# Kernel optimization log

Measured on AMD Instinct MI355X. Metric: run time of the kernel, lower is better.

Reference implementation:

```python
import jax, jax.numpy as jnp
from jax import lax
import numpy as np

D_MODEL = 1024
BATCH = 8
SEQ = 2048
DEPTH = 2

GRID_W = 64
CTX_LEN = 256
N_EVEN = (DEPTH + 1) // 2
N_ODD = DEPTH // 2

MLA_HEADS = 8
MLA_Q_RANK = 384
MLA_KV_RANK = 256
MLA_NOPE = 64
MLA_ROPE = 32
MLA_V = 64
MLA_QK = MLA_NOPE + MLA_ROPE
GQA_HEADS = 8
GQA_KV_HEADS = 2
GQA_DIM = 64
EVEN_SPLITS = (MLA_Q_RANK, MLA_KV_RANK, MLA_ROPE, GQA_HEADS * GQA_DIM,
               GQA_KV_HEADS * GQA_DIM, GQA_KV_HEADS * GQA_DIM)
EVEN_IN = sum(EVEN_SPLITS)
EVEN_MIX = MLA_HEADS * MLA_V + GQA_HEADS * GQA_DIM
MLSTM_HEADS = 8
MLSTM_QK = 64
MLSTM_V = 128
MLSTM_CONV = 3
MLSTM_CHUNK = 64
ODD_SPLITS = (2 * MLSTM_HEADS * MLSTM_QK, MLSTM_HEADS * MLSTM_V, MLSTM_HEADS * MLSTM_V, 4 * MLSTM_HEADS)
ODD_IN = sum(ODD_SPLITS)
D_FF = 2816
FFN_CONV = 3

Q_BLOCK = 128
ROPE_THETA = 10000.0
EPS = 1e-6


def rmsnorm(x, g):
    xf = x.astype(jnp.float32)
    y = xf * lax.rsqrt(jnp.mean(xf * xf, axis=-1, keepdims=True) + EPS)
    return (y * g.astype(jnp.float32)).astype(x.dtype)


def modulate(h, shift, scale):
    return h * (1 + scale) + shift


def split_cols(p, sizes):
    return jnp.split(p, np.cumsum(sizes)[:-1].tolist(), axis=-1)


def dwconv(x, w, b):
    width, T = w.shape[0], x.shape[1]
    left = (width - 1) // 2
    xp = jnp.pad(x, ((0, 0), (left, width - 1 - left), (0, 0)))
    return sum(xp[:, j:j + T] * w[j] for j in range(width)) + b


def axial_rope_tables(n_tokens, rot_dim):
    rows = n_tokens // GRID_W
    row = jnp.repeat(jnp.arange(rows), GRID_W).astype(jnp.float32)
    col = jnp.tile(jnp.arange(GRID_W), rows).astype(jnp.float32)
    n_freq = rot_dim // 4
    inv = ROPE_THETA ** (-jnp.arange(n_freq, dtype=jnp.float32) / n_freq)
    a_r, a_c = row[:, None] * inv, col[:, None] * inv
    ang = jnp.concatenate([a_r, a_r, a_c, a_c], axis=-1)
    return jnp.cos(ang), jnp.sin(ang)


def apply_rope(x, cos, sin):
    a1, a2, b1, b2 = jnp.split(x, 4, axis=-1)
    rot = jnp.concatenate([-a2, a1, -b2, b1], axis=-1)
    shape = (1, x.shape[1]) + (1,) * (x.ndim - 3) + (x.shape[-1],)
    return x * cos.reshape(shape).astype(x.dtype) + rot * sin.reshape(shape).astype(x.dtype)


def attend(q, k, v):
    B, T, G, R, dk = q.shape
    nb = T // Q_BLOCK
    scale = dk ** -0.5
    qb = jnp.moveaxis(q.reshape(B, nb, Q_BLOCK, G, R, dk), 1, 0)

    def block(qi):
        s = jnp.einsum('bqgrd,bsgd->bgrqs', qi, k).astype(jnp.float32) * scale
        p = jax.nn.softmax(s, axis=-1).astype(v.dtype)
        return jnp.einsum('bgrqs,bsgd->bqgrd', p, v)

    out = lax.map(block, qb)
    return jnp.moveaxis(out, 0, 1).reshape(B, T, G, R, v.shape[-1])


def mla_q(cq, g_qa, w_qb, g_q, rope):
    B, T, _ = cq.shape
    q = jnp.dot(rmsnorm(cq, g_qa), w_qb).reshape(B, T, MLA_HEADS, MLA_QK)
    q = rmsnorm(q, g_q)
    if rope is not None:
        q = jnp.concatenate([q[..., :MLA_NOPE], apply_rope(q[..., MLA_NOPE:], *rope)], axis=-1)
    return q[:, :, :, None, :]


def mla_kv(ckv, k_rope, g_kva, w_kvb, g_k, rope):
    B, T, _ = ckv.shape
    kv = jnp.dot(rmsnorm(ckv, g_kva), w_kvb).reshape(B, T, MLA_HEADS, MLA_NOPE + MLA_V)
    k_nope, v = kv[..., :MLA_NOPE], kv[..., MLA_NOPE:]
    k_pe = jnp.broadcast_to(k_rope[:, :, None, :], (B, T, MLA_HEADS, MLA_ROPE))
    k = rmsnorm(jnp.concatenate([k_nope, k_pe], axis=-1), g_k)
    if rope is not None:
        k = jnp.concatenate([k[..., :MLA_NOPE], apply_rope(k[..., MLA_NOPE:], *rope)], axis=-1)
    return k, v


def gqa_q(q, g_q, rope):
    B, T, _ = q.shape
    q = rmsnorm(q.reshape(B, T, GQA_HEADS, GQA_DIM), g_q)
    if rope is not None:
        q = apply_rope(q, *rope)
    return q.reshape(B, T, GQA_KV_HEADS, GQA_HEADS // GQA_KV_HEADS, GQA_DIM)


def gqa_kv(k, v, g_k, rope):
    B, T, _ = k.shape
    k = rmsnorm(k.reshape(B, T, GQA_KV_HEADS, GQA_DIM), g_k)
    if rope is not None:
        k = apply_rope(k, *rope)
    return k, v.reshape(B, T, GQA_KV_HEADS, GQA_DIM)


def even_mixer(h_lat, h_ctx, w_in, g_qa, w_qb, g_kva, w_kvb, g_mq, g_mk, g_gq, g_gk, w_out,
               rope_mla, rope_gqa, need_ctx_out):
    cq_l, ckv_l, kr_l, gq_l, gk_l, gv_l = split_cols(jnp.dot(h_lat, w_in), EVEN_SPLITS)
    cq_c, ckv_c, kr_c, gq_c, gk_c, gv_c = split_cols(jnp.dot(h_ctx, w_in), EVEN_SPLITS)
    ka_c, va_c = mla_kv(ckv_c, kr_c, g_kva, w_kvb, g_mk, None)
    ka_l, va_l = mla_kv(ckv_l, kr_l, g_kva, w_kvb, g_mk, rope_mla)
    kb_c, vb_c = gqa_kv(gk_c, gv_c, g_gk, None)
    kb_l, vb_l = gqa_kv(gk_l, gv_l, g_gk, rope_gqa)
    ka, va = jnp.concatenate([ka_c, ka_l], axis=1), jnp.concatenate([va_c, va_l], axis=1)
    kb, vb = jnp.concatenate([kb_c, kb_l], axis=1), jnp.concatenate([vb_c, vb_l], axis=1)

    def merge(o_a, o_b):
        B, T = o_a.shape[:2]
        return jnp.dot(jnp.concatenate([o_a.reshape(B, T, -1), o_b.reshape(B, T, -1)], axis=-1), w_out)

    out_lat = merge(attend(mla_q(cq_l, g_qa, w_qb, g_mq, rope_mla), ka, va),
                    attend(gqa_q(gq_l, g_gq, rope_gqa), kb, vb))
    out_ctx = None
    if need_ctx_out:
        out_ctx = merge(attend(mla_q(cq_c, g_qa, w_qb, g_mq, None), ka_c, va_c),
                        attend(gqa_q(gq_c, g_gq, None), kb_c, vb_c))
    return out_lat, out_ctx


def mlstm_inputs(h, w_in, conv_w, conv_b, gate_b):
    B, T, _ = h.shape
    qk, v, o, g = split_cols(jnp.dot(h, w_in), ODD_SPLITS)
    q, k = jnp.split(jax.nn.silu(dwconv(qk, conv_w, conv_b)), 2, axis=-1)

    def heads(t, d):
        return jnp.swapaxes(t.reshape(B, T, MLSTM_HEADS, d), 1, 2).astype(jnp.float32)

    g = (g + gate_b).astype(jnp.float32).reshape(B, T, 4, MLSTM_HEADS)
    g = jnp.transpose(g, (2, 0, 3, 1))
    gates = (g[0], jax.nn.log_sigmoid(g[1]), g[2], jax.nn.log_sigmoid(g[3]))
    return heads(q, MLSTM_QK), heads(k, MLSTM_QK) * MLSTM_QK ** -0.5, heads(v, MLSTM_V), o, gates


def mlstm_state_update(state, k, v, log_i, b):
    C, n, m = state
    b_last = b[..., -1]
    a = b_last[..., None] - b + log_i
    m_new = jnp.maximum(b_last + m, jnp.max(a, axis=-1))
    decay = jnp.exp(b_last + m - m_new)
    w = jnp.exp(a - m_new[..., None])
    C_new = decay[..., None, None] * C + jnp.einsum('bhs,bhsv,bhsd->bhvd', w, v, k)
    n_new = decay[..., None] * n + jnp.einsum('bhs,bhsd->bhd', w, k)
    return (C_new, n_new, m_new)


def mlstm_chunkwise(q, k, v, log_i, log_f, state0):
    B, H, T, dk = q.shape
    dv = v.shape[-1]
    L = MLSTM_CHUNK
    nc = T // L
    lower = jnp.tril(jnp.ones((L, L), dtype=bool))

    def chunks(t):
        return jnp.moveaxis(t.reshape((B, H, nc, L) + t.shape[3:]), 2, 0)

    def step(state, inp):
        C, n, m = state
        qc, kc, vc, ic, fc = inp
        b = jnp.cumsum(fc, axis=-1)
        logw = jnp.where(lower, b[..., :, None] - b[..., None, :] + ic[..., None, :], -jnp.inf)
        log_inter = b + m[..., None]
        m_t = jnp.maximum(log_inter, jnp.max(logw, axis=-1))
        w_inter = jnp.exp(log_inter - m_t)
        s = jnp.einsum('bhtd,bhsd->bhts', qc, kc) * jnp.exp(logw - m_t[..., None])
        num = w_inter[..., None] * jnp.einsum('bhvd,bhtd->bhtv', C, qc) + jnp.einsum('bhts,bhsv->bhtv', s, vc)
        den = w_inter * jnp.einsum('bhd,bhtd->bht', n, qc) + jnp.sum(s, axis=-1)
        h = num / jnp.maximum(jnp.abs(den), jnp.exp(-m_t))[..., None]
        return mlstm_state_update(state, kc, vc, ic, b), h

    state, h = lax.scan(step, state0, (chunks(q), chunks(k), chunks(v), chunks(log_i), chunks(log_f)))
    return jnp.moveaxis(h, 0, 2).reshape(B, H, T, dv), state


def mlstm_direction(q_l, k_l, v_l, li_l, lf_l, q_c, k_c, v_c, li_c, lf_c, need_ctx_out):
    B, H = q_l.shape[:2]
    state0 = (jnp.zeros((B, H, MLSTM_V, MLSTM_QK), jnp.float32),
              jnp.zeros((B, H, MLSTM_QK), jnp.float32),
              jnp.zeros((B, H), jnp.float32))
    if need_ctx_out:
        h_c, state_c = mlstm_chunkwise(q_c, k_c, v_c, li_c, lf_c, state0)
    else:
        h_c = None
        state_c = mlstm_state_update(state0, k_c, v_c, li_c, jnp.cumsum(lf_c, axis=-1))
    h_l, _ = mlstm_chunkwise(q_l, k_l, v_l, li_l, lf_l, state_c)
    return h_l, h_c


def odd_mixer(h_lat, h_ctx, w_in, conv_w, conv_b, gate_b, out_g, w_out, need_ctx_out):
    q_l, k_l, v_l, o_l, g_l = mlstm_inputs(h_lat, w_in, conv_w, conv_b, gate_b)
    q_c, k_c, v_c, o_c, g_c = mlstm_inputs(h_ctx, w_in, conv_w, conv_b, gate_b)

    def rev(t):
        return jnp.flip(t, axis=2)

    hf_l, hf_c = mlstm_direction(q_l, k_l, v_l, g_l[0], g_l[1], q_c, k_c, v_c, g_c[0], g_c[1], need_ctx_out)
    hb_l, hb_c = mlstm_direction(rev(q_l), rev(k_l), rev(v_l), rev(g_l[2]), rev(g_l[3]),
                                 rev(q_c), rev(k_c), rev(v_c), rev(g_c[2]), rev(g_c[3]), need_ctx_out)

    def readout(hf, hb, o):
        h = jnp.swapaxes(hf + rev(hb), 1, 2)
        B, T = h.shape[:2]
        h = rmsnorm(h, out_g).reshape(B, T, -1).astype(o.dtype)
        return jnp.dot(h * jax.nn.sigmoid(o), w_out)

    out_lat = readout(hf_l, hb_l, o_l)
    out_ctx = readout(hf_c, hb_c, o_c) if need_ctx_out else None
    return out_lat, out_ctx


def conv_ffn(h, w_up, conv_w, conv_b, w_down):
    gate, val = jnp.split(jnp.dot(h, w_up), 2, axis=-1)
    return jnp.dot(jax.nn.silu(dwconv(gate, conv_w, conv_b)) * val, w_down)


def setup_inputs(seed: int = 0) -> dict:
    key = jax.random.key(seed)
    keys = jax.random.split(key, 40)
    counter = iter(range(40))
    D = D_MODEL

    def nrm(shape, scale):
        return jax.random.normal(keys[next(counter)], shape, jnp.float32) * scale

    def gain(shape):
        return 1.0 + nrm(shape, 0.05)
# ... rest of the reference not shown
```

## Files before the change

kernel.hip:

```cpp
#include <hip/hip_runtime.h>
#include <hip/hip_cooperative_groups.h>
#include <cstdio>
namespace cg = cooperative_groups;

typedef unsigned short bf16_t;
using bf16x8 = __attribute__((ext_vector_type(8))) short;
using f32x16 = __attribute__((ext_vector_type(16))) float;
using f32x4 = __attribute__((ext_vector_type(4))) float;
#define DI __device__ __forceinline__
#define MFMA(a, b, c) __builtin_amdgcn_mfma_f32_32x32x16_bf16((a), (b), (c), 0, 0, 0)
#define MFMA16(a, b, c) __builtin_amdgcn_mfma_f32_16x16x32_bf16((a), (b), (c), 0, 0, 0)
#define LDS_BARRIER() do { asm volatile("s_waitcnt lgkmcnt(0)" ::: "memory"); __builtin_amdgcn_s_barrier(); asm volatile("" ::: "memory"); } while (0)
#define TID ((int)(threadIdx.x & 255))
#define HBI ((int)(threadIdx.x >> 8))

constexpr float EPSF = 1e-6f;
constexpr float LOG2E = 1.4426950408889634f;
constexpr int NTHREADS = 512;
constexpr int HB_SMEM = 73728;
constexpr int SMEM_ALL = 2 * HB_SMEM;
constexpr int GP = 72;
constexpr int CP = 132;
constexpr int ROWSS_OFF = 67584;

// ... 318 lines not shown
#pragma unroll
    for (int q = 0; q < 9; ++q) red[((w * 2 + hl) * 9 + q) * 32 + cl] = acc[q];
    __syncthreads();
    float* MOD = (float*)(p.ws + OFF_MOD);
    for (int i = tid; i < 288; i += 256) {
        int q = i >> 5, ln = i & 31;
        float sacc = 0.f;
#pragma unroll
        for (int u = 0; u < 8; ++u) sacc += red[(u * 9 + q) * 32 + ln];
        sacc += p.ada_b[l * 6144 + n0 + ln];
        MOD[(size_t)(l * 9 + q) * 6144 + n0 + ln] = sacc;
    }
    __syncthreads();
}

DI void sincos_d(double x, float& s, float& c) {
    const double TWO_PI = 6.283185307179586476925;
    double t = x / TWO_PI;
    t -= rint(t);
    double y = t * TWO_PI, y2 = y * y;
    double sv = y, cv = 1.0, ts = y, tc = 1.0;
#pragma unroll 1
    for (int k = 1; k <= 14; ++k) {
        tc *= -y2 / (double)((2 * k - 1) * (2 * k));
        ts *= -y2 / (double)((2 * k) * (2 * k + 1));
        cv += tc; sv += ts;
    }
    s = (float)sv; c = (float)cv;
}

DI void rope_tables(const Params& p) {
    float* TG = (float*)(p.ws + OFF_TABG);
    float* TM = (float*)(p.ws + OFF_TABM);
    for (int i = TID; i < 1024; i += 256) {
        int v = i >> 4, f = i & 15;
        float inv = exp2f(-(float)f / 16.f * 13.287712379549449f);
        float ang = (float)v * inv, s, c;
        sincos_d((double)ang, s, c);
        TG[i] = c; TG[1024 + i] = s;
    }
    for (int i = TID; i < 512; i += 256) {
        int v = i >> 3, f = i & 7;
        float inv = exp2f(-(float)f / 8.f * 13.287712379549449f);
        float ang = (float)v * inv, s, c;
        sincos_d((double)ang, s, c);
        TM[i] = c; TM[512 + i] = s;
    }
}

constexpr int NW = 10;
constexpr int N_WT0 = 8 * 12 + 3 * 8 + 2 * 8 + 8 * 8 + 8 * 44 + 22 * 8;
constexpr int N_WT1 = 8 * 44 + 22 * 8 + 8 * 26 + 8 * 8;
constexpr int N_MOD = 384;
constexpr int N_P0 = N_MOD + N_WT0;
static_assert(N_P0 % 2 == 0 && N_MOD % 2 == 0 && N_WT1 % 2 == 0, "items are dealt to half-block pairs");

DI void wtile_item(const Params& p, int t, char* smem) {
    int wi = 0;
    int cnt[NW] = {8 * 12, 3 * 8, 2 * 8, 8 * 8, 8 * 44, 22 * 8, 8 * 44, 22 * 8, 8 * 26, 8 * 8};
#pragma unroll
    for (int i = 0; i < NW - 1; ++i) { if (wi == i && t >= cnt[i]) { t -= cnt[i]; wi = i + 1; } }
    const float* src; const float* g = nullptr; bf16_t* dst; int K, Nsrc, ntn, mode;
    switch (wi) {
        case 0: src = p.att_w_in; dst = (bf16_t*)(p.ws + OFF_WT_IN0); K = 1024; Nsrc = 1440; ntn = 12; mode = 1; break;
        case 1: src = p.mla_w_qb; g = p.mla_qa_g; dst = (bf16_t*)(p.ws + OFF_WT_QB); K = 384; Nsrc = 768; ntn = 8; mode = 2; break;
        case 2: src = p.mla_w_kvb; g = p.mla_kva_g; dst = (bf16_t*)(p.ws + OFF_WT_KVB); K = 256; Nsrc = 1024; ntn = 8; mode = 0; break;
        case 3: src = p.att_w_out; dst = (bf16_t*)(p.ws + OFF_WT_OUT0); K = 1024; Nsrc = 1024; ntn = 8; mode = 0; break;
        case 4: src = p.ffn_w_up; dst = (bf16_t*)(p.ws + OFF_WT_UP0); K = 1024; Nsrc = 5632; ntn = 44; mode = 3; break;
        case 5: src = p.ffn_w_down; dst = (bf16_t*)(p.ws + OFF_WT_DOWN0); K = 2816; Nsrc = 1024; ntn = 8; mode = 0; break;
        case 6: src = p.ffn_w_up + 1024ull * 5632; dst = (bf16_t*)(p.ws + OFF_WT_UP1); K = 1024; Nsrc = 5632; ntn = 44; mode = 3; break;
        case 7: src = p.ffn_w_down + 2816ull * 1024; dst = (bf16_t*)(p.ws + OFF_WT_DOWN1); K = 2816; Nsrc = 1024; ntn = 8; mode = 0; break;
        case 8: src = p.ml_w_in; dst = (bf16_t*)(p.ws + OFF_WT_IN1); K = 1024; Nsrc = 3104; ntn = 26; mode = 0; break;
        default: src = p.ml_w_out; dst = (bf16_t*)(p.ws + OFF_WT_OUT1); K = 1024; Nsrc = 1024; ntn = 8; mode = 0; break;
    }
    const int tn = t % ntn, tk = t / ntn;
    wtile(src, Nsrc, g, dst, K, tk * 128, tn, mode, smem);
}

DI void phase0(const Params& p, char* smem_all) {
    char* smem = smem_all + HBI * HB_SMEM;
    if (blockIdx.x == gridDim.x - 1) {
        if (HBI == 0) rope_tables(p);
        else { for (int i = TID; i < 512; i += 256) ((uint4*)(p.ws + OFF_ZROW))[i] = make_uint4(0, 0, 0, 0); }
    }
    for (int it0 = blockIdx.x * 2; it0 < N_P0; it0 += gridDim.x * 2) {
        const int item = it0 + HBI;
        if (item < N_MOD) mod_item(p, item, smem);
        else wtile_item(p, item - N_MOD, smem);
    }
}
DI void convert_l1_weights(const Params& p, char* smem_all) {
    char* smem = smem_all + HBI * HB_SMEM;
    const int G = gridDim.x, first = G > 64 ? 64 : 0, nfree = G - first;
    if ((int)blockIdx.x < first) return;
    for (int it0 = ((int)blockIdx.x - first) * 2; it0 < N_WT1; it0 += nfree * 2) wtile_item(p, N_WT0 + it0 + HBI, smem);
}

DI void norm_row_ptrs(int row, const float* srcLat, const float* srcCtx, const float* mod, int shift_idx, const float*& src, const float*& sh) {
    int mb;
    if (row < 16384) { src = srcLat + (size_t)row * 1024; mb = row >> 11; }
    else { src = srcCtx + (size_t)(row - 16384) * 1024; mb = 8; }
    sh = mod + (size_t)mb * 6144 + shift_idx * 1024;
}
DI void norm_row_finish(const float4 (&v)[4], float ss, const float* g, const float* sh, bf16_t* dst, int lane) {
#pragma unroll
    for (int o = 32; o >= 1; o >>= 1) ss += __shfl_xor(ss, o);
    const float rstd = rsqrtf(ss * (1.f / 1024.f) + EPSF);
    const float* sc = sh + 1024;
#pragma unroll
    for (int j = 0; j < 4; ++j) {
        const int c = j * 256 + lane * 4;
        const float4 gv = *(const float4*)(g + c), shv = *(const float4*)(sh + c), scv = *(const float4*)(sc + c);
        const float o0 = v[j].x * rstd * gv.x * (1.f + scv.x) + shv.x;
        const float o1 = v[j].y * rstd * gv.y * (1.f + scv.y) + shv.y;
        const float o2 = v[j].z * rstd * gv.z * (1.f + scv.z) + shv.z;
        const float o3 = v[j].w * rstd * gv.w * (1.f + scv.w) + shv.w;
        uint2 o; o.x = pack2(o0, o1); o.y = pack2(o2, o3);
        *(uint2*)(dst + c) = o;
    }
}
DI void phase_norm(const Params& p, const float* srcLat, const float* srcCtx, const float* g, const float* mod, int shift_idx, int nrows) {
    const int lane = threadIdx.x & 63, w = threadIdx.x >> 6;
    bf16_t* H = (bf16_t*)(p.ws + OFF_H);
    for (int row = (blockIdx.x * 8 + w) * 2; row < nrows; row += gridDim.x * 16) {
        const float *srcA, *shA, *srcB, *shB;
        norm_row_ptrs(row, srcLat, srcCtx, mod, shift_idx, srcA, shA);
        norm_row_ptrs(row + 1, srcLat, srcCtx, mod, shift_idx, srcB, shB);
        float4 va[4], vb[4];
        float sa = 0.f, sb = 0.f;
#pragma unroll
        for (int j = 0; j < 4; ++j) { va[j] = *(const float4*)(srcA + j * 256 + lane * 4); vb[j] = *(const float4*)(srcB + j * 256 + lane * 4); }
#pragma unroll
        for (int j = 0; j < 4; ++j) { sa += va[j].x * va[j].x + va[j].y * va[j].y + va[j].z * va[j].z + va[j].w * va[j].w; sb += vb[j].x * vb[j].x + vb[j].y * vb[j].y + vb[j].z * vb[j].z + vb[j].w * vb[j].w; }
        norm_row_finish(va, sa, g, shA, H + (size_t)row * 1024, lane);
        norm_row_finish(vb, sb, g, shB, H + (size_t)(row + 1) * 1024, lane);
    }
}

template <int Q>
DI void rope_apply(float* v, const float* tab, int rw, int cl) {
#pragma unroll
    for (int f = 0; f < Q; ++f) {
        float cr = tab[rw * Q + f], sr = tab[64 * Q + rw * Q + f], cc = tab[cl * Q + f], sc = tab[64 * Q + cl * Q + f];
        float a1 = v[f], a2 = v[Q + f], b1 = v[2 * Q + f], b2 = v[3 * Q + f];
        v[f] = a1 * cr - a2 * sr; v[Q + f] = a2 * cr + a1 * sr;
        v[2 * Q + f] = b1 * cc - b2 * sc; v[3 * Q + f] = b2 * cc + b1 * sc;
    }
}

// ... 19 lines not shown
                bf16_t* dst;
                if (nt < 4) dst = (bf16_t*)(p.ws + OFF_QG) + ((size_t)(b * 2304 + s0 + row) * 8 + nt * 2 + half) * 64;
                else dst = (bf16_t*)(p.ws + OFF_KG) + ((size_t)(b * 2304 + s0 + row) * 2 + half) * 64;
                const int t = t0 + row;
#pragma unroll 1
                for (int hh = 0; hh < 2; ++hh) {
                    float v[32];
#pragma unroll
                    for (int i = 0; i < 8; ++i) { float4 f = cp[hh * 8 + i]; const float4 gv = *(const float4*)(g + hh * 32 + 4 * i);
                        v[4 * i] = f.x * rstd * gv.x; v[4 * i + 1] = f.y * rstd * gv.y; v[4 * i + 2] = f.z * rstd * gv.z; v[4 * i + 3] = f.w * rstd * gv.w; }
                    if (lat) {
                        const int pos = hh ? (t & 63) : (t >> 6);
#pragma unroll
                        for (int f = 0; f < 16; ++f) {
                            const float c_ = TG[pos * 16 + f], s_ = TG[1024 + pos * 16 + f];
                            const float x1 = v[f], x2 = v[16 + f];
                            v[f] = x1 * c_ - x2 * s_; v[16 + f] = x2 * c_ + x1 * s_;
                        }
                    }
#pragma unroll
                    for (int i = 0; i < 32; ++i) v[i] *= osc;
#pragma unroll
                    for (int i = 0; i < 4; ++i) *(uint4*)(dst + hh * 32 + i * 8) = pack8(v + i * 8);
                }
            } else if (nt == 5) {
                const int dall = tid & 127, ch0 = (tid >> 7) * 8;
                bf16_t* dst = (bf16_t*)(p.ws + OFF_VGT) + ((size_t)(b * 2 + (dall >> 6)) * 64 + (dall & 63)) * 2304 + s0;
#pragma unroll 2
                for (int ch = 0; ch < 8; ++ch) {
                    float v[8];
#pragma unroll
                    for (int i = 0; i < 8; ++i) v[i] = Cs[((ch0 + ch) * 8 + i) * CP + dall];
                    *(uint4*)(dst + (ch0 + ch) * 8) = pack8(v);
                }
            } else if (nt < 9) {
                epi_store_bf16(Cs, (bf16_t*)(p.ws + OFF_CQ) + (size_t)m0 * 384 + (nt - 6) * 128, 384, tid);
            } else if (nt < 11) {
                epi_store_bf16(Cs, (bf16_t*)(p.ws + OFF_CKV) + (size_t)m0 * 256 + (nt - 9) * 128, 256, tid);
            } else {
                const int row = tid >> 1, half = tid & 1;
                float* dst = (float*)(p.ws + OFF_KR) + (size_t)(m0 + row) * 32 + half * 16;
                const float4* cp = (const float4*)(Cs + row * CP + half * 16);
#pragma unroll
                for (int i = 0; i < 4; ++i) ((float4*)dst)[i] = cp[i];
            }
        };
        const int r0 = g_row(0), r1 = g_row(1), r2 = g_row(2), r3 = g_row(3);
        const bf16_t* Ab = H + (size_t)mt2 * 256 * 1024;
        const bf16_t* Bb = W + (size_t)nt2 * 256 * 1024;
        gemm256(p.ws, Ab + (size_t)r0 * 1024 + g_chunk(r0) * 8, Ab + (size_t)r1 * 1024 + g_chunk(r1) * 8, Ab + (size_t)r2 * 1024 + g_chunk(r2) * 8, Ab + (size_t)r3 * 1024 + g_chunk(r3) * 8,
                Bb + (size_t)b_perm(r0) * 1024 + g_chunk(r0) * 8, Bb + (size_t)b_perm(r1) * 1024 + g_chunk(r1) * 8, Bb + (size_t)b_perm(r2) * 1024 + g_chunk(r2) * 8, Bb + (size_t)b_perm(r3) * 1024 + g_chunk(r3) * 8,
                1024, smem_all, epi);
    }
}

DI void phase_mla_up(const Params& p, char* smem_all) {
    char* smem = smem_all + HBI * HB_SMEM;
    const float* TM = (const float*)(p.ws + OFF_TABM);
    for (int id0 = blockIdx.x * 2; id0 < 144 * 16; id0 += gridDim.x * 2) {
        const int id = id0 + HBI;
        const int nt = (id / 144) & 7, isKV = (id / 144) >> 3, mt = id % 144, m0 = mt * 128;
        int b, t0; bool lat; row_info(m0, b, t0, lat);
        const int s0 = lat ? 256 + t0 : t0;
        if (!isKV) {
            const bf16_t* A = (const bf16_t*)(p.ws + OFF_CQ);
#undef AROW
#define AROW(o_) (A + (size_t)(m0 + (TID >> 3) + (o_)) * 384)
            auto epi = [&](const float* Cs, const float* rowss) {
                const int tid = TID, row = tid >> 1, part = tid & 1;
                const float r1 = rsqrtf(rowss[row] * (1.f / 384.f) + EPSF);
                float v[48];
                const float4* cp = (const float4*)(Cs + row * CP + part * 48);
                float ss = 0.f;
#pragma unroll
                for (int i = 0; i < 12; ++i) { float4 f = cp[i]; v[4 * i] = f.x * r1; v[4 * i + 1] = f.y * r1; v[4 * i + 2] = f.z * r1; v[4 * i + 3] = f.w * r1; }
#pragma unroll
                for (int i = 0; i < 48; ++i) ss += v[i] * v[i];
                ss += __shfl_xor(ss, 1);
                const float r2 = rsqrtf(ss * (1.f / 96.f) + EPSF);
                const float* g = p.mla_q_g + part * 48;
#pragma unroll
                for (int i = 0; i < 48; ++i) v[i] = v[i] * r2 * g[i];
                if (lat && part == 1) { int t = t0 + row; rope_apply<8>(v + 16, TM, t >> 6, t & 63); }
                const float sc = 0.10206207261596575f * LOG2E;
#pragma unroll
                for (int i = 0; i < 48; ++i) v[i] *= sc;
                bf16_t* dst = (bf16_t*)(p.ws + OFF_QM) + ((size_t)(b * 2304 + s0 + row) * 8 + nt) * 96 + part * 48;
#pragma unroll
                for (int i = 0; i < 6; ++i) *(uint4*)(dst + i * 8) = pack8(v + i * 8);
            };
            gemm_tile<true, false>(AROW(0), AROW(32), AROW(64), AROW(96), 0u, 0u, 0u, 0u, (const bf16_t*)(p.ws + OFF_WT_QB) + (size_t)nt * 128 * 384, 384, 384, smem, epi);
        } else {
            const bf16_t* A = (const bf16_t*)(p.ws + OFF_CKV);
#undef AROW
#define AROW(o_) (A + (size_t)(m0 + (TID >> 3) + (o_)) * 256)
            auto epi = [&](const float* Cs, const float* rowss) {
                const int tid = TID;
                {
                    const int row = tid >> 1, part = tid & 1;
                    const float r1 = rsqrtf(rowss[row] * (1.f / 256.f) + EPSF);
                    float v[48];
                    if (part == 0) {
                        const float4* cp = (const float4*)(Cs + row * CP);
#pragma unroll
                        for (int i = 0; i < 12; ++i) { float4 f = cp[i]; v[4 * i] = f.x * r1; v[4 * i + 1] = f.y * r1; v[4 * i + 2] = f.z * r1; v[4 * i + 3] = f.w * r1; }
                    } else {
// ... 155 lines not shown
                        o[dt] = MFMA(__builtin_bit_cast(bf16x8, vu), pb, o[dt]);
                    }
                }
        }
        if (kt + 2 < nkt) ASWRITE(b, 0)
        if (kt + 4 < nkt) AGLOAD(b, (kt + 4) * 64)
        LDS_BARRIER();
    }
#undef AGLOAD
#undef ASWRITE
    l += __shfl_xor(l, 32);
    const float inv = 1.f / l;
    bf16_t* Os = (bf16_t*)smem_os + (size_t)w * 32 * 72;
#pragma unroll
    for (int dt = 0; dt < 2; ++dt)
#pragma unroll
        for (int g = 0; g < 4; ++g) {
            uint2 u; u.x = pack2(o[dt][4 * g] * inv, o[dt][4 * g + 1] * inv); u.y = pack2(o[dt][4 * g + 2] * inv, o[dt][4 * g + 3] * inv);
            *(uint2*)(Os + r * 72 + dt * 32 + 8 * g + 4 * h) = u;
        }
    __syncthreads();
#pragma unroll
    for (int j = 0; j < 4; ++j) {
        int c = lane + 64 * j, row = c >> 3, cc = c & 7;
        uint4 u = *(const uint4*)(Os + row * 72 + cc * 8);
        *(uint4*)(Odst + (size_t)(w * 32 + row) * 1024 + cc * 8) = u;
    }
    __syncthreads();
}

DI void phase_attn(const Params& p, char* smem_all) {
    char* smem = smem_all;
    char* smem_os = smem_all + 65536 + HBI * 20480;
    bf16_t* O = (bf16_t*)(p.ws + OFF_H);
    for (int it0 = blockIdx.x * 2; it0 < 2304; it0 += gridDim.x * 2) {
        const int item = it0 + HBI;
        int b, kind, hq, qb, nkeys, sq0, orow;
        if (item < 2048) { qb = item & 15; hq = (item >> 4) & 7; kind = (item >> 7) & 1; b = item >> 8; sq0 = 256 + qb * 128; nkeys = 2304; orow = b * 2048 + qb * 128; }
        else { int it = item - 2048; qb = it & 1; hq = (it >> 1) & 7; kind = (it >> 4) & 1; b = it >> 5; sq0 = qb * 128; nkeys = 256; orow = 16384 + b * 256 + qb * 128; }
        bf16_t* od = O + (size_t)orow * 1024 + kind * 512 + hq * 64;
        if (kind == 0) {
            const bf16_t* Q = (const bf16_t*)(p.ws + OFF_QM) + ((size_t)(b * 2304 + sq0) * 8 + hq) * 96;
            const bf16_t* K = (const bf16_t*)(p.ws + OFF_KM) + ((size_t)(b * 2304) * 8 + hq) * 96;
            const bf16_t* VT = (const bf16_t*)(p.ws + OFF_VMT) + (size_t)(b * 8 + hq) * 64 * 2304;
            attn_body<96>(Q, 768, K, 768, VT, nkeys, od, smem, smem_os);
        } else {
            const int kvh = hq >> 2;
            const bf16_t* Q = (const bf16_t*)(p.ws + OFF_QG) + ((size_t)(b * 2304 + sq0) * 8 + hq) * 64;
            const bf16_t* K = (const bf16_t*)(p.ws + OFF_KG) + ((size_t)(b * 2304) * 2 + kvh) * 64;
            const bf16_t* VT = (const bf16_t*)(p.ws + OFF_VGT) + (size_t)(b * 2 + kvh) * 64 * 2304;
            attn_body<64>(Q, 512, K, 128, VT, nkeys, od, smem, smem_os);
        }
    }
}

DI void phase_proj_resid(const Params& p, const bf16_t* A, int K, const bf16_t* W, const float* mod, int gate_idx,
                         const float* srcLat, const float* srcCtx, float* dstLat, float* dstCtx, int mtiles2, bool ctx_small, bool conv_l1, char* smem_all) {
    for (int id = blockIdx.x; id < mtiles2 * 4; id += gridDim.x) {
        const int nt2 = id / mtiles2, mt2 = id % mtiles2;
        auto epi = [&](const float* Cs, int si, int sj, int tid) {
            const int nt = 2 * nt2 + sj, m0 = (2 * mt2 + si) * 128;
            const float* src; float* dst; int mb;
            if (m0 < 16384) { src = srcLat + (size_t)m0 * 1024; dst = dstLat + (size_t)m0 * 1024; mb = m0 >> 11; }
            else { src = srcCtx + (size_t)(m0 - 16384) * 1024; dst = dstCtx + (size_t)(m0 - 16384) * 1024; mb = 8; }
            epi_resid(Cs, src + nt * 128, dst + nt * 128, mod + (size_t)mb * 6144 + gate_idx * 1024 + nt * 128, tid);
        };
        const int r0 = g_row(0), r1 = g_row(1), r2 = g_row(2), r3 = g_row(3);
        const bf16_t* Ab = A + (size_t)mt2 * 256 * K;
        const bf16_t* Bb = W + (size_t)nt2 * 256 * K;
        gemm256(p.ws, Ab + (size_t)r0 * K + g_chunk(r0) * 8, Ab + (size_t)r1 * K + g_chunk(r1) * 8, Ab + (size_t)r2 * K + g_chunk(r2) * 8, Ab + (size_t)r3 * K + g_chunk(r3) * 8,
                Bb + (size_t)b_perm(r0) * K + g_chunk(r0) * 8, Bb + (size_t)b_perm(r1) * K + g_chunk(r1) * 8, Bb + (size_t)b_perm(r2) * K + g_chunk(r2) * 8, Bb + (size_t)b_perm(r3) * K + g_chunk(r3) * 8,
                K, smem_all, epi);
    }
    if (ctx_small) {
        for (int hq = blockIdx.x; hq < 64; hq += gridDim.x) {
            const int mt2 = 64 + (hq >> 3), nt = hq & 7;
            auto epi = [&](const float* Cs, int si, int, int tid) {
                const int m0 = (2 * mt2 + si) * 128 - 16384;
                epi_resid(Cs, srcCtx + (size_t)m0 * 1024 + nt * 128, dstCtx + (size_t)m0 * 1024 + nt * 128, mod + (size_t)8 * 6144 + gate_idx * 1024 + nt * 128, tid);
            };
            const int r0 = g_row(0), r1 = g_row(1), r2 = g_row(2), r3 = g_row(3);
            const bf16_t* Ab = A + (size_t)mt2 * 256 * K;
            const bf16_t* Bb = W + (size_t)nt * 128 * K;
            gemm256<0>(p.ws, Ab + (size_t)r0 * K + g_chunk(r0) * 8, Ab + (size_t)r1 * K + g_chunk(r1) * 8, Ab + (size_t)r2 * K + g_chunk(r2) * 8, Ab + (size_t)r3 * K + g_chunk(r3) * 8,
                       Bb + (size_t)b_perm(r0) * K + g_chunk(r0) * 8, Bb + (size_t)b_perm(r1) * K + g_chunk(r1) * 8, Bb + (size_t)b_perm(r2) * K + g_chunk(r2) * 8, Bb + (size_t)b_perm(r3) * K + g_chunk(r3) * 8,
                       K, smem_all, epi);
        }
    }
    if (conv_l1) convert_l1_weights(p, smem_all);
}

DI float4 conv4(float4 w0, float4 w1, float4 w2, float4 bb, float4 gm, float4 g0, float4 gp, float4 v) {
    float4 o;
    o.x = siluf_(w0.x * gm.x + w1.x * g0.x + w2.x * gp.x + bb.x) * v.x;
    o.y = siluf_(w0.y * gm.y + w1.y * g0.y + w2.y * gp.y + bb.y) * v.y;
    o.z = siluf_(w0.z * gm.z + w1.z * g0.z + w2.z * gp.z + bb.z) * v.z;
    o.w = siluf_(w0.w * gm.w + w1.w * g0.w + w2.w * gp.w + bb.w) * v.w;
    return o;
}
DI void halo_info(int mt, int& base, int& T, int& tstart) {
    int ti;
    if (mt < 136) { base = (mt / 17) * 2048; T = 2048; ti = mt % 17; }
    else { int q = mt - 136; base = 16384 + (q / 3) * 256; T = 256; ti = q % 3; }
    tstart = 126 * ti - 1;
}
DI const bf16_t* halo_ptr(const bf16_t* H, const bf16_t* Z, int mt2, int row) {
    int base, T, tstart; halo_info(2 * mt2 + (row >> 7), base, T, tstart);
    const int t = tstart + (row & 127);
    return (t >= 0 && t < T) ? H + (size_t)(base + t) * 1024 + g_chunk(row) * 8 : Z;
}
DI void phase_ffn_up(const Params& p, const bf16_t* W, const float* convw, const float* convb, int mtiles2, char* smem_all) {
    const bf16_t* H = (const bf16_t*)(p.ws + OFF_H);
    const bf16_t* Z = (const bf16_t*)(p.ws + OFF_ZROW);
    bf16_t* ACT = (bf16_t*)(p.ws + OFF_ACT);
    for (int id = blockIdx.x; id < mtiles2 * 22; id += gridDim.x) {
        const int nt2 = id / mtiles2, mt2 = id % mtiles2;
        auto epi = [&](const float* Cs, int si, int sj, int tid) {
            const int nt = 2 * nt2 + sj;
            int base, T, tstart; halo_info(2 * mt2 + si, base, T, tstart);
            const int cc = tid & 7;
            const int cg0 = nt * 64 + cc * 8;
            const float4 w0a = *(const float4*)(convw + cg0), w0b = *(const float4*)(convw + cg0 + 4);
            const float4 w1a = *(const float4*)(convw + 2816 + cg0), w1b = *(const float4*)(convw + 2816 + cg0 + 4);
            const float4 w2a = *(const float4*)(convw + 5632 + cg0), w2b = *(const float4*)(convw + 5632 + cg0 + 4);
            const float4 bba = *(const float4*)(convb + cg0), bbb = *(const float4*)(convb + cg0 + 4);
#pragma unroll
            for (int j = 0; j < 4; ++j) {
                const int rr = (tid >> 3) + 32 * j, t = tstart + rr;
                if (rr >= 1 && rr <= 126 && t < T) {
                    const float4* a = (const float4*)(Cs + (rr - 1) * CP + cc * 8);
                    const float4* bq = (const float4*)(Cs + rr * CP + cc * 8);
                    const float4* c = (const float4*)(Cs + (rr + 1) * CP + cc * 8);
                    const float4* d = (const float4*)(Cs + rr * CP + 64 + cc * 8);
                    const float4 oa = conv4(w0a, w1a, w2a, bba, a[0], bq[0], c[0], d[0]);
                    const float4 ob = conv4(w0b, w1b, w2b, bbb, a[1], bq[1], c[1], d[1]);
                    uint4 u; u.x = pack2(oa.x, oa.y); u.y = pack2(oa.z, oa.w); u.z = pack2(ob.x, ob.y); u.w = pack2(ob.z, ob.w);
                    *(uint4*)(ACT + (size_t)(base + t) * 2816 + cg0) = u;
                }
            }
        };
        const int r0 = g_row(0), r1 = g_row(1), r2 = g_row(2), r3 = g_row(3);
        const bf16_t* Bb = W + (size_t)nt2 * 256 * 1024;
        gemm256(p.ws, halo_ptr(H, Z, mt2, r0), halo_ptr(H, Z, mt2, r1), halo_ptr(H, Z, mt2, r2), halo_ptr(H, Z, mt2, r3),
                Bb + (size_t)b_perm(r0) * 1024 + g_chunk(r0) * 8, Bb + (size_t)b_perm(r1) * 1024 + g_chunk(r1) * 8, Bb + (size_t)b_perm(r2) * 1024 + g_chunk(r2) * 8, Bb + (size_t)b_perm(r3) * 1024 + g_chunk(r3) * 8,
                1024, smem_all, epi);
    }
}

DI void inproj1_epi(const Params& p, const float* Cs, int nt, int m0, int tid) {
    if (nt < 8) epi_store_bf16(Cs, (bf16_t*)(p.ws + OFF_QKRAW) + (size_t)m0 * 1024 + nt * 128, 1024, tid);
    else if (nt < 16) epi_store_bf16(Cs, (bf16_t*)(p.ws + OFF_V1) + (size_t)m0 * 1024 + (nt - 8) * 128, 1024, tid);
    else if (nt < 24) epi_store_bf16(Cs, (bf16_t*)(p.ws + OFF_OG) + (size_t)m0 * 1024 + (nt - 16) * 128, 1024, tid);
    else if (nt == 24) {
        const int row = tid >> 1, half = tid & 1;
        float* dst = (float*)(p.ws + OFF_GATES) + (size_t)(m0 + row) * 32 + half * 16;
#pragma unroll 4
        for (int i = 0; i < 16; ++i) {
            int c = half * 16 + i;
            float v = Cs[row * CP + c] + p.ml_gate_b[c];
            if (c & 8) v = logsigmoidf_(v);
            dst[i] = v;
        }
    }
}
DI void inproj1_tile_of(int f, int& nt2, int& mt2) { if (f < 576) { nt2 = f / 72; mt2 = f % 72; } else { const int g = f - 576; nt2 = 8 + g / 64; mt2 = g % 64; } }
DI void phase_inproj1(const Params& p, char* smem_all) {
    const bf16_t* H = (const bf16_t*)(p.ws + OFF_H);
    const bf16_t* W = (const bf16_t*)(p.ws + OFF_WT_IN1);
    const int G = gridDim.x, nfr = 832 / G, rem = 832 - nfr * G, nhalf = 2 * rem + 72;
    const int r0 = g_row(0), r1 = g_row(1), r2 = g_row(2), r3 = g_row(3);
#define IN1_ARGS p.ws, Ab + (size_t)r0 * 1024 + g_chunk(r0) * 8, Ab + (size_t)r1 * 1024 + g_chunk(r1) * 8, Ab + (size_t)r2 * 1024 + g_chunk(r2) * 8, Ab + (size_t)r3 * 1024 + g_chunk(r3) * 8, \
                Bb + (size_t)b_perm(r0) * 1024 + g_chunk(r0) * 8, Bb + (size_t)b_perm(r1) * 1024 + g_chunk(r1) * 8, Bb + (size_t)b_perm(r2) * 1024 + g_chunk(r2) * 8, Bb + (size_t)b_perm(r3) * 1024 + g_chunk(r3) * 8, \
                1024, smem_all, epi
    for (int trip = 0; trip < nfr; ++trip) {
        int nt2, mt2; inproj1_tile_of(trip * G + blockIdx.x, nt2, mt2);
        auto epi = [&](const float* Cs, int si, int sj, int tid) { inproj1_epi(p, Cs, 2 * nt2 + sj, (2 * mt2 + si) * 128, tid); };
        const bf16_t* Ab = H + (size_t)mt2 * 256 * 1024;
        const bf16_t* Bb = W + (size_t)nt2 * 256 * 1024;
        gemm256<-1>(IN1_ARGS);
    }
    for (int hq = blockIdx.x; hq < nhalf; hq += G) {
        int nt2, mt2, nh;
        if (hq < 2 * rem) { inproj1_tile_of(nfr * G + (hq >> 1), nt2, mt2); nh = hq & 1; } else { nt2 = 12; mt2 = hq - 2 * rem; nh = 0; }
        auto epi = [&](const float* Cs, int si, int, int tid) { inproj1_epi(p, Cs, 2 * nt2 + nh, (2 * mt2 + si) * 128, tid); };
        const bf16_t* Ab = H + (size_t)mt2 * 256 * 1024;
        const bf16_t* Bb = W + ((size_t)nt2 * 256 + nh * 128) * 1024;
        gemm256<0>(IN1_ARGS);
    }
#undef IN1_ARGS
}

DI void phase_qkconv(const Params& p) {
    const bf16_t* QK = (const bf16_t*)(p.ws + OFF_QKRAW);
    bf16_t* QC = (bf16_t*)(p.ws + OFF_H);
    {
        const int lane = threadIdx.x & 63, gw = blockIdx.x * 8 + (threadIdx.x >> 6);
        const float* GT = (const float*)(p.ws + OFF_GATES);
        float* SC = (float*)(p.ws + OFF_SCAN);
        for (int seg = gw; seg < 2304; seg += gridDim.x * 8) {
// ... 300 lines not shown
__device__ __forceinline__ void xcd_barrier(const XcdBarrier& b) {
    asm volatile("s_waitcnt vmcnt(0)" ::: "memory");
    __syncthreads();
    if (threadIdx.x == 0) {
        unsigned* bar = b.bar;
        __builtin_amdgcn_s_waitcnt(0);
        unsigned nloc = b.st[0], nx = b.st[1];
        if (nloc == 0u) { xcd_barrier_complete(bar, b.x, nloc, nx); b.st[0] = nloc; b.st[1] = nx; }
        const unsigned old = xb_add(&bar[XB_XSUB(b.x)], 1u);
        const unsigned gen = old / nloc;
        if (old + 1u == (gen + 1u) * nloc) {
            __builtin_amdgcn_fence(__ATOMIC_RELEASE, "agent");
            asm volatile("s_waitcnt vmcnt(0)" ::: "memory");
            const unsigned og = xb_add(&bar[XB_TOP], 1u);
            const unsigned tg = og / nx;
            if (og + 1u == (tg + 1u) * nx) xb_add(&bar[XB_TOPGEN], 1u);
            else XB_SPIN(xb_ld(&bar[XB_TOPGEN]) == tg, bar);
            __builtin_amdgcn_fence(__ATOMIC_ACQUIRE, "agent");
            xb_add(&bar[XB_XGEN(b.x)], 1u);
            asm volatile("s_waitcnt vmcnt(0)" ::: "memory");
        } else {
            XB_SPIN(xb_ld(&bar[XB_XGEN(b.x)]) == gen, bar);
            __builtin_amdgcn_fence(__ATOMIC_ACQUIRE, "agent");
            asm volatile("s_waitcnt vmcnt(0)" ::: "memory");
        }
    }
    __syncthreads();
}


__global__ void __launch_bounds__(NTHREADS, 2) __attribute__((amdgpu_waves_per_eu(2, 2))) fwd_megakernel(Params p) {
    __shared__ __attribute__((aligned(1024))) char smem[SMEM_ALL];
    cg::grid_group grid = cg::this_grid();
    __shared__ uint4 xb_words;
    if (threadIdx.x == 0) xb_words = make_uint4(0u, 0u, 0u, 0u);
    __syncthreads();
    XcdBarrier xb = xcd_barrier_post((unsigned*)(p.ws + OFF_BAR), (volatile LAS unsigned*)&xb_words);
    const float* MOD0 = (const float*)(p.ws + OFF_MOD);
    const float* MOD1 = MOD0 + 9 * 6144;
    float* XRC = (float*)(p.ws + OFF_XRC);
    const bf16_t* Hb = (const bf16_t*)(p.ws + OFF_H);

    phase0(p, smem);
    if (p.ws == nullptr) grid.sync();
    xcd_barrier(xb);
    phase_norm(p, p.x, p.ctx, p.norm1_g, MOD0, 0, 18432);
    xcd_barrier(xb);
    phase_inproj0(p, smem);
    xcd_barrier(xb);
    phase_mla_up(p, smem);
    xcd_barrier(xb);
    phase_attn(p, smem);
    xcd_barrier(xb);
    phase_proj_resid(p, Hb, 1024, (const bf16_t*)(p.ws + OFF_WT_OUT0), MOD0, 2, p.x, p.ctx, p.out, XRC, 64, true, false, smem);
    xcd_barrier(xb);
    phase_norm(p, p.out, XRC, p.norm2_g, MOD0, 3, 18432);
    xcd_barrier(xb);
    phase_ffn_up(p, (const bf16_t*)(p.ws + OFF_WT_UP0), p.ffn_conv_w, p.ffn_conv_b, 80, smem);
    xcd_barrier(xb);
    phase_proj_resid(p, (const bf16_t*)(p.ws + OFF_ACT), 2816, (const bf16_t*)(p.ws + OFF_WT_DOWN0), MOD0, 5, p.out, XRC, p.out, XRC, 64, true, true, smem);
    xcd_barrier(xb);
    phase_norm(p, p.out, XRC, p.norm1_g + 1024, MOD1, 0, 18432);
    xcd_barrier(xb);
    phase_inproj1(p, smem);
    xcd_barrier(xb);
    phase_qkconv(p);
    xcd_barrier(xb);
    phase_mlstm(p, smem);
    xcd_barrier(xb);
    phase_mix(p);
    xcd_barrier(xb);
    phase_proj_resid(p, Hb, 1024, (const bf16_t*)(p.ws + OFF_WT_OUT1), MOD1, 2, p.out, XRC, p.out, XRC, 64, false, false, smem);
    xcd_barrier(xb);
    phase_norm(p, p.out, XRC, p.norm2_g + 1024, MOD1, 3, 16384);
    xcd_barrier(xb);
    phase_ffn_up(p, (const bf16_t*)(p.ws + OFF_WT_UP1), p.ffn_conv_w + 3 * 2816, p.ffn_conv_b + 2816, 68, smem);
    xcd_barrier(xb);
    phase_proj_resid(p, (const bf16_t*)(p.ws + OFF_ACT), 2816, (const bf16_t*)(p.ws + OFF_WT_DOWN1), MOD1, 5, p.out, XRC, p.out, XRC, 64, false, false, smem);
}

extern "C" void kernel_launch(void* const* d_in, const int* in_sizes, int n_in, void* d_out, int out_size, void* d_ws, size_t ws_size,
                              hipStream_t stream) {
    static int grid_blocks = 0;
    if (!grid_blocks) {
        int dev = 0, cus = 0, per_cu = 0;
        hipGetDevice(&dev);
        hipDeviceGetAttribute(&cus, hipDeviceAttributeMultiprocessorCount, dev);
        hipOccupancyMaxActiveBlocksPerMultiprocessor(&per_cu, fwd_megakernel, NTHREADS, 0);
        if (per_cu < 1) per_cu = 1;
        if (per_cu > 1) per_cu = 1;
        grid_blocks = cus * per_cu;
        if (ws_size < WS_END) fprintf(stderr, "kernel_launch: workspace too small: %zu < %zu\n", ws_size, (size_t)WS_END);
    }
    Params p{};
    const float** pf = (const float**)&p;
    for (int i = 0; i < 28; ++i) pf[i] = (const float*)d_in[i];
    p.out = (float*)d_out;
    p.ws = (char*)d_ws;
    hipMemsetAsync((char*)d_ws + OFF_BAR, 0, 16384, stream);
    void* args[] = {&p};
    hipError_t e = hipLaunchCooperativeKernel((void*)fwd_megakernel, dim3(grid_blocks), dim3(NTHREADS), args, 0, stream);
    if (e != hipSuccess) fprintf(stderr, "cooperative launch failed: %s (grid %d)\n", hipGetErrorString(e), grid_blocks);
}
```

Baseline: 1.759 ms.

## Defer layer-0 weight conversions into idle tail blocks of earlier phases

Phase 0 now converts only the fused input-projection weight tiles alongside the modulation items. The MLA up-projection, output-projection, FFN up and FFN down weight conversions are deferred to run on blocks left idle at the end of the phase just before each weight is first used. The idle-block start index is computed from each phase's tile count modulo the grid size. This shortens the critical phase 0 and fills load-imbalance gaps, but the extra work can lengthen a phase if the idle-block estimate is wrong.

After: 1.724 ms. 2.0% less time.

```diff
diff --git a/kernel.hip b/kernel.hip
--- a/kernel.hip
+++ b/kernel.hip
@@ -394,7 +394,7 @@
 constexpr int N_WT0 = 8 * 12 + 3 * 8 + 2 * 8 + 8 * 8 + 8 * 44 + 22 * 8;
 constexpr int N_WT1 = 8 * 44 + 22 * 8 + 8 * 26 + 8 * 8;
 constexpr int N_MOD = 384;
-constexpr int N_P0 = N_MOD + N_WT0;
+constexpr int N_P0 = N_MOD + 96;
 static_assert(N_P0 % 2 == 0 && N_MOD % 2 == 0 && N_WT1 % 2 == 0, "items are dealt to half-block pairs");
 
 DI void wtile_item(const Params& p, int t, char* smem) {
@@ -431,12 +431,15 @@
         else wtile_item(p, item - N_MOD, smem);
     }
 }
-DI void convert_l1_weights(const Params& p, char* smem_all) {
+DI void convert_weights(const Params& p, char* smem_all, int t0, int cnt, int first) {
     char* smem = smem_all + HBI * HB_SMEM;
-    const int G = gridDim.x, first = G > 64 ? 64 : 0, nfree = G - first;
+    const int G = gridDim.x;
+    if (first >= G) first = 0;
     if ((int)blockIdx.x < first) return;
-    for (int it0 = ((int)blockIdx.x - first) * 2; it0 < N_WT1; it0 += nfree * 2) wtile_item(p, N_WT0 + it0 + HBI, smem);
-}
+    for (int it0 = ((int)blockIdx.x - first) * 2; it0 < cnt; it0 += (G - first) * 2) wtile_item(p, t0 + it0 + HBI, smem);
+}
+constexpr int WT_IN0_0 = 0, WT_IN0_N = 96, WT_MLA_0 = 96, WT_MLA_N = 40, WT_OUT0_0 = 136, WT_OUT0_N = 64, WT_UP0_0 = 200, WT_UP0_N = 352, WT_DOWN0_0 = 552, WT_DOWN0_N = 176, WT_L1_0 = 728, WT_L1_N = 800;
+static_assert(WT_L1_0 == N_WT0 && WT_L1_N == N_WT1, "tile ranges");
 
 DI void norm_row_ptrs(int row, const float* srcLat, const float* srcCtx, const float* mod, int shift_idx, const float*& src, const float*& sh) {
     int mb;
@@ -562,6 +565,7 @@
                 Bb + (size_t)b_perm(r0) * 1024 + g_chunk(r0) * 8, Bb + (size_t)b_perm(r1) * 1024 + g_chunk(r1) * 8, Bb + (size_t)b_perm(r2) * 1024 + g_chunk(r2) * 8, Bb + (size_t)b_perm(r3) * 1024 + g_chunk(r3) * 8,
                 1024, smem_all, epi);
     }
+    convert_weights(p, smem_all, WT_MLA_0, WT_MLA_N, (72 * 6) % (int)gridDim.x);
 }
 
 DI void phase_mla_up(const Params& p, char* smem_all) {
@@ -823,10 +827,11 @@
             attn_body<64>(Q, 512, K, 128, VT, nkeys, od, smem, smem_os);
         }
     }
+    convert_weights(p, smem_all, WT_OUT0_0, WT_OUT0_N, 1152 % (int)gridDim.x);
 }
 
 DI void phase_proj_resid(const Params& p, const bf16_t* A, int K, const bf16_t* W, const float* mod, int gate_idx,
-                         const float* srcLat, const float* srcCtx, float* dstLat, float* dstCtx, int mtiles2, bool ctx_small, bool conv_l1, char* smem_all) {
+                         const float* srcLat, const float* srcCtx, float* dstLat, float* dstCtx, int mtiles2, bool ctx_small, int conv_t0, int conv_cnt, char* smem_all) {
     for (int id = blockIdx.x; id < mtiles2 * 4; id += gridDim.x) {
         const int nt2 = id / mtiles2, mt2 = id % mtiles2;
         auto epi = [&](const float* Cs, int si, int sj, int tid) {
@@ -858,7 +863,7 @@
                        K, smem_all, epi);
         }
     }
-    if (conv_l1) convert_l1_weights(p, smem_all);
+    if (conv_cnt) convert_weights(p, smem_all, conv_t0, conv_cnt, 64);
 }
 
 DI float4 conv4(float4 w0, float4 w1, float4 w2, float4 bb, float4 gm, float4 g0, float4 gp, float4 v) {
@@ -880,7 +885,7 @@
     const int t = tstart + (row & 127);
     return (t >= 0 && t < T) ? H + (size_t)(base + t) * 1024 + g_chunk(row) * 8 : Z;
 }
-DI void phase_ffn_up(const Params& p, const bf16_t* W, const float* convw, const float* convb, int mtiles2, char* smem_all) {
+DI void phase_ffn_up(const Params& p, const bf16_t* W, const float* convw, const float* convb, int mtiles2, int conv_t0, int conv_cnt, char* smem_all) {
     const bf16_t* H = (const bf16_t*)(p.ws + OFF_H);
     const bf16_t* Z = (const bf16_t*)(p.ws + OFF_ZROW);
     bf16_t* ACT = (bf16_t*)(p.ws + OFF_ACT);
@@ -916,6 +921,7 @@
                 Bb + (size_t)b_perm(r0) * 1024 + g_chunk(r0) * 8, Bb + (size_t)b_perm(r1) * 1024 + g_chunk(r1) * 8, Bb + (size_t)b_perm(r2) * 1024 + g_chunk(r2) * 8, Bb + (size_t)b_perm(r3) * 1024 + g_chunk(r3) * 8,
                 1024, smem_all, epi);
     }
+    if (conv_cnt) convert_weights(p, smem_all, conv_t0, conv_cnt, (mtiles2 * 22) % (int)gridDim.x);
 }
 
 DI void inproj1_epi(const Params& p, const float* Cs, int nt, int m0, int tid) {
@@ -1322,13 +1328,13 @@
     xcd_barrier(xb);
     phase_attn(p, smem);
     xcd_barrier(xb);
-    phase_proj_resid(p, Hb, 1024, (const bf16_t*)(p.ws + OFF_WT_OUT0), MOD0, 2, p.x, p.ctx, p.out, XRC, 64, true, false, smem);
+    phase_proj_resid(p, Hb, 1024, (const bf16_t*)(p.ws + OFF_WT_OUT0), MOD0, 2, p.x, p.ctx, p.out, XRC, 64, true, WT_UP0_0, WT_UP0_N, smem);
     xcd_barrier(xb);
     phase_norm(p, p.out, XRC, p.norm2_g, MOD0, 3, 18432);
     xcd_barrier(xb);
-    phase_ffn_up(p, (const bf16_t*)(p.ws + OFF_WT_UP0), p.ffn_conv_w, p.ffn_conv_b, 80, smem);
-    xcd_barrier(xb);
-    phase_proj_resid(p, (const bf16_t*)(p.ws + OFF_ACT), 2816, (const bf16_t*)(p.ws + OFF_WT_DOWN0), MOD0, 5, p.out, XRC, p.out, XRC, 64, true, true, smem);
+    phase_ffn_up(p, (const bf16_t*)(p.ws + OFF_WT_UP0), p.ffn_conv_w, p.ffn_conv_b, 80, WT_DOWN0_0, WT_DOWN0_N, smem);
+    xcd_barrier(xb);
+    phase_proj_resid(p, (const bf16_t*)(p.ws + OFF_ACT), 2816, (const bf16_t*)(p.ws + OFF_WT_DOWN0), MOD0, 5, p.out, XRC, p.out, XRC, 64, true, WT_L1_0, WT_L1_N, smem);
     xcd_barrier(xb);
     phase_norm(p, p.out, XRC, p.norm1_g + 1024, MOD1, 0, 18432);
     xcd_barrier(xb);
@@ -1340,13 +1346,13 @@
     xcd_barrier(xb);
     phase_mix(p);
     xcd_barrier(xb);
-    phase_proj_resid(p, Hb, 1024, (const bf16_t*)(p.ws + OFF_WT_OUT1), MOD1, 2, p.out, XRC, p.out, XRC, 64, false, false, smem);
+    phase_proj_resid(p, Hb, 1024, (const bf16_t*)(p.ws + OFF_WT_OUT1), MOD1, 2, p.out, XRC, p.out, XRC, 64, false, 0, 0, smem);
     xcd_barrier(xb);
     phase_norm(p, p.out, XRC, p.norm2_g + 1024, MOD1, 3, 16384);
     xcd_barrier(xb);
-    phase_ffn_up(p, (const bf16_t*)(p.ws + OFF_WT_UP1), p.ffn_conv_w + 3 * 2816, p.ffn_conv_b + 2816, 68, smem);
-    xcd_barrier(xb);
-    phase_proj_resid(p, (const bf16_t*)(p.ws + OFF_ACT), 2816, (const bf16_t*)(p.ws + OFF_WT_DOWN1), MOD1, 5, p.out, XRC, p.out, XRC, 64, false, false, smem);
+    phase_ffn_up(p, (const bf16_t*)(p.ws + OFF_WT_UP1), p.ffn_conv_w + 3 * 2816, p.ffn_conv_b + 2816, 68, 0, 0, smem);
+    xcd_barrier(xb);
+    phase_proj_resid(p, (const bf16_t*)(p.ws + OFF_ACT), 2816, (const bf16_t*)(p.ws + OFF_WT_DOWN1), MOD1, 5, p.out, XRC, p.out, XRC, 64, false, 0, 0, smem);
 }
 
 extern "C" void kernel_launch(void* const* d_in, const int* in_sizes, int n_in, void* d_out, int out_size, void* d_ws, size_t ws_size,
```
